# Optimization experiments

Measured on AMD Instinct MI355X. Metric: run time of the kernel, lower is better.

## Reference

```python
"""Interleaved hybrid decoder trunk: chunked causal spatial-gating MLP (gMLP) and multi-scale causal pooling mixer (PoolFormer), each layer wrapped in a macaron pair of half-step SwiGLU FFNs, with pre-RMSNorm and plain residual adds.

Inputs: x (BATCH, SEQ, D_MODEL) float32 plus per-layer parameters stacked over layers.
Output: (BATCH, SEQ, D_MODEL).
Layer i uses mixer A if i % 2 == 0, else mixer B.
"""
import jax, jax.numpy as jnp
from jax import lax

D_MODEL = 1024
BATCH = 16
SEQ = 2048
DEPTH = 2

N_MIXERS = 2
N_A_LAYERS = (DEPTH + 1) // 2
N_B_LAYERS = DEPTH // 2
D_FF = ((8 * D_MODEL // 3 + 127) // 128) * 128
CHUNK = 128
A_DIM = 2 * D_MODEL
A_HEADS = 8
A_HEAD_DIM = A_DIM // A_HEADS
POOL_WINDOWS = (2, 4, 8, 16)
B_GROUPS = len(POOL_WINDOWS)
B_DIM = D_MODEL
B_GROUP_DIM = B_DIM // B_GROUPS
EPS = 1e-6


def rmsnorm(x, g):
    xf = x.astype(jnp.float32)
    y = xf * lax.rsqrt(jnp.mean(xf * xf, axis=-1, keepdims=True) + EPS)
    return (y * g.astype(jnp.float32)).astype(x.dtype)


def swiglu(h, w_in, w_out):
    gate, up = jnp.split(h @ w_in, 2, axis=-1)
    return (jax.nn.silu(gate) * up) @ w_out


def chunked_sgu(h, w_in, v_norm, w_s, b_s, w_out):
    bsz, seq, _ = h.shape
    z = jax.nn.gelu(h @ w_in)
    u, v = jnp.split(z, 2, axis=-1)
    v = rmsnorm(v, v_norm)
    v = v.reshape(bsz, seq // CHUNK, CHUNK, A_HEADS, A_HEAD_DIM)
    causal = jnp.tril(jnp.ones((CHUNK, CHUNK), dtype=bool))
    ws = jnp.where(causal[None], w_s, jnp.zeros_like(w_s))
    gate = jnp.einsum('hts,bcshd->bcthd', ws, v) + b_s.T[None, None, :, :, None]
    gate = gate.reshape(bsz, seq, A_DIM)
    return (u * gate) @ w_out


def causal_mean(x, window):
    seq = x.shape[1]
    c = jnp.cumsum(x.astype(jnp.float32), axis=1)
    c_prev = jnp.pad(c, ((0, 0), (window, 0), (0, 0)))[:, :seq]
    cnt = jnp.minimum(jnp.arange(1, seq + 1), window).astype(jnp.float32)[None, :, None]
    return ((c - c_prev) / cnt).astype(x.dtype)


def pool_mixer(h, w_in, w_grp, scale, w_out):
    bsz, seq, _ = h.shape
    p = h @ w_in
    groups = jnp.split(p, B_GROUPS, axis=-1)
    pooled = jnp.stack([causal_mean(g, w) - g for g, w in zip(groups, POOL_WINDOWS)], axis=2)
    y = jnp.einsum('bsgc,gcd->bsgd', pooled, w_grp).reshape(bsz, seq, B_DIM)
    return (y * scale) @ w_out


def setup_inputs(seed: int = 0) -> dict:
    key = jax.random.key(seed)
    ks = jax.random.split(key, 16)
    f32 = jnp.float32
    nrm = lambda k, shape, fan_in: jax.random.normal(k, shape, f32) * (fan_in ** -0.5)
    gain = lambda k, shape: 1.0 + 0.02 * jax.random.normal(k, shape, f32)
    return {
        "x": jax.random.normal(ks[0], (BATCH, SEQ, D_MODEL), f32),
        "ffn_norm": gain(ks[1], (DEPTH, 2, D_MODEL)),
        "ffn_w_in": nrm(ks[2], (DEPTH, 2, D_MODEL, 2 * D_FF), D_MODEL),
        "ffn_w_out": nrm(ks[3], (DEPTH, 2, D_FF, D_MODEL), D_FF),
        "mix_norm": gain(ks[4], (DEPTH, D_MODEL)),
        "a_w_in": nrm(ks[5], (N_A_LAYERS, D_MODEL, 2 * A_DIM), D_MODEL),
        "a_v_norm": gain(ks[6], (N_A_LAYERS, A_DIM)),
        "a_w_s": nrm(ks[7], (N_A_LAYERS, A_HEADS, CHUNK, CHUNK), CHUNK),
        "a_b_s": 1.0 + 0.02 * jax.random.normal(ks[8], (N_A_LAYERS, A_HEADS, CHUNK), f32),
        "a_w_out": nrm(ks[9], (N_A_LAYERS, A_DIM, D_MODEL), A_DIM),
        "b_w_in": nrm(ks[10], (N_B_LAYERS, D_MODEL, B_DIM), D_MODEL),
        "b_w_grp": nrm(ks[11], (N_B_LAYERS, B_GROUPS, B_GROUP_DIM, B_GROUP_DIM), B_GROUP_DIM),
        "b_scale": gain(ks[12], (N_B_LAYERS, B_DIM)),
        "b_w_out": nrm(ks[13], (N_B_LAYERS, B_DIM, D_MODEL), B_DIM),
        "final_norm": gain(ks[14], (D_MODEL,)),
    }


def reference(x, ffn_norm, ffn_w_in, ffn_w_out, mix_norm, a_w_in, a_v_norm, a_w_s, a_b_s,
              a_w_out, b_w_in, b_w_grp, b_scale, b_w_out, final_norm):
    for i in range(DEPTH):
        x = x + 0.5 * swiglu(rmsnorm(x, ffn_norm[i, 0]), ffn_w_in[i, 0], ffn_w_out[i, 0])
        h = rmsnorm(x, mix_norm[i])
        j = i // N_MIXERS
        if i % N_MIXERS == 0:
            x = x + chunked_sgu(h, a_w_in[j], a_v_norm[j], a_w_s[j], a_b_s[j], a_w_out[j])
        else:
            x = x + pool_mixer(h, b_w_in[j], b_w_grp[j], b_scale[j], b_w_out[j])
        x = x + 0.5 * swiglu(rmsnorm(x, ffn_norm[i, 1]), ffn_w_in[i, 1], ffn_w_out[i, 1])
    return rmsnorm(x, final_norm)
```

## Files before the change

### kernel.hip

```cpp
#include <hip/hip_runtime.h>
#include <hip/hip_cooperative_groups.h>
#include <cstdio>
#include <cstdint>
namespace cg = cooperative_groups;
namespace pg8 {
#define PG8_LAS __attribute__((address_space(3)))
typedef unsigned short bf16_t;
typedef short bf16x8 __attribute__((ext_vector_type(8)));
typedef float f32x4 __attribute__((ext_vector_type(4)));
typedef unsigned u32x4 __attribute__((ext_vector_type(4)));
constexpr int BM = 256, BK = 64, HALF = 128, HTB = HALF * BK * 2  , STAGE_BYTES = 8 * HTB, NXCD = 8, WGM = 8;

__host__ __device__ __forceinline__ int lds_byte(int r, int c) { const int st = (r >> 4) * 2 + (c >> 5), rr = r & 15, cc = c & 31, ob = rr * 64 + cc * 2; return st * 1024 + (ob ^ (((ob >> 9) & 1) << 5)); }
__host__ __device__ __forceinline__ void stage_rc(int b, int& R, int& C) { const int st = b / 1024, sb = b % 1024, swz = sb ^ (((sb >> 9) & 1) << 5); R = (st >> 1) * 16 + swz / 64; C = (st & 1) * 32 + (swz % 64) / 2; }
__host__ __device__ __forceinline__ int perm32(int rho) { const int n = rho >> 4, i = rho & 15; return 8 * (i >> 2) + 4 * n + (i & 3); }

struct Unit { int pm, pn; };
struct Gemm { const bf16_t* A; const bf16_t* Bt; int M, N, K; };

struct StaticOrder {
    int nM, nN, nwg, G, c;
    __host__ __device__ void init(int M, int N, int G_, int c_) { nM = M / BM; nN = N / BM; nwg = nM * nN; G = G_; c = c_; }
    __host__ __device__ bool next(int i, Unit& u) const {
        const long L = (long)i * G + c; if (L >= nwg) return false;
        int wgid = (int)L; { const int q = nwg / NXCD, r = nwg % NXCD, xcd = wgid % NXCD, off = wgid / NXCD; wgid = (xcd < r ? xcd * (q + 1) : r * (q + 1) + (xcd - r) * q) + off; }
        const int nig = WGM * nN, gid = wgid / nig, fm = gid * WGM, gsz = (nM - fm) < WGM ? (nM - fm) : WGM;
        u.pm = fm + ((wgid % nig) % gsz); u.pn = (wgid % nig) / gsz; return true;
    }
    __device__ __forceinline__ void a_ready(const Unit&) const {}
    __device__ __forceinline__ void done(const Unit&) const {}
};

__device__ __forceinline__ unsigned cvt_pk_bf16(float lo, float hi) { unsigned r; asm volatile("v_cvt_pk_bf16_f32 %0, %1, %2" : "=v"(r) : "v"(lo), "v"(hi)); return r; }
constexpr float EPS = 1e-6f;
typedef float f32x2 __attribute__((ext_vector_type(2)));
__device__ __forceinline__ float rstd_row(const float* ssq4, int row, float inv_n) {
    const f32x4 p = *(const f32x4*)(ssq4 + (size_t)row * 4);
    return __builtin_amdgcn_rsqf(((p[0] + p[1]) + (p[2] + p[3])) * inv_n + EPS);
}
__device__ __forceinline__ float rstd_lds(const PG8_LAS float* R4, int lrow, float inv_n) {
    const f32x4 p = *(const PG8_LAS f32x4*)(R4 + lrow * 4);
    return __builtin_amdgcn_rsqf(((p[0] + p[1]) + (p[2] + p[3])) * inv_n + EPS);
}
__device__ __forceinline__ void rows_prefetch(const float* ssq4, PG8_LAS float* R4, const Unit& u, int wid, int lane) {
    if (wid < 4) __builtin_amdgcn_global_load_lds((const unsigned*)(ssq4 + (size_t)(u.pm * BM + wid * 64 + lane) * 4), (PG8_LAS unsigned*)(R4 + wid * 256), 16, 0, 0);
}
__device__ __forceinline__ float silu_f(float g) { return g * __builtin_amdgcn_rcpf(1.0f + __builtin_amdgcn_exp2f(g * -1.4426950408889634f)); }
__device__ __forceinline__ float gelu_f(float x) { const float t = x * (1.0f + 0.044715f * x * x); return x * __builtin_amdgcn_rcpf(1.0f + __builtin_amdgcn_exp2f(t * -2.3022082090378f)); }

struct EpiSwiGLU {
    static constexpr bool PERM = true, AFTER_DRAIN = false;
    bf16_t* H; int ldh; const float* ssq; PG8_LAS float* R4;
    __device__ __forceinline__ void prefetch(const Unit& u, int wid, int lane) const { rows_prefetch(ssq, R4, u, wid, lane); }
    __device__ __forceinline__ void operator()(const f32x4 (&acc)[2][2][4][2], const Unit& u, int wr, int wc, int fr, int fq) const {
        const int row0 = u.pm * BM + wr * 64 + fr, col0 = u.pn * HALF + wc * 32 + 8 * fq;
#pragma unroll
        for (int ai = 0; ai < 2; ++ai)
#pragma unroll
            for (int m = 0; m < 4; ++m) {
                const int r = row0 + ai * HALF + m * 16; const float rs = rstd_lds(R4, ai * HALF + wr * 64 + m * 16 + fr, 1.0f / 1024.0f);
                u32x4 w; const float cexp = rs * -1.4426950408889634f, rs2 = rs * rs;
#pragma unroll
                for (int n = 0; n < 2; ++n)
#pragma unroll
                    for (int h = 0; h < 2; ++h) { const f32x2 g = (f32x2){acc[ai][0][m][n][2 * h], acc[ai][0][m][n][2 * h + 1]}, up = (f32x2){acc[ai][1][m][n][2 * h], acc[ai][1][m][n][2 * h + 1]};
                        const f32x2 p = (g * up) * rs2, t = g * cexp; f32x2 e; e.x = __builtin_amdgcn_exp2f(t.x); e.y = __builtin_amdgcn_exp2f(t.y);
                        const f32x2 d = e + 1.0f; f32x2 rc; rc.x = __builtin_amdgcn_rcpf(d.x); rc.y = __builtin_amdgcn_rcpf(d.y); const f32x2 o = p * rc;
                        w[2 * n + h] = cvt_pk_bf16(o.x, o.y); }
                *(u32x4*)(H + (size_t)r * ldh + col0) = w;
            }
    }
};
template <int ACT> struct EpiAct {
    static constexpr bool PERM = true, AFTER_DRAIN = false;
    bf16_t* O0; bf16_t* O1; int ldc; int split; const float* ssq; float* ssqv; PG8_LAS float* P; PG8_LAS float* R4;
    __device__ __forceinline__ void prefetch(const Unit& u, int wid, int lane) const { rows_prefetch(ssq, R4, u, wid, lane); }
    __device__ __forceinline__ void operator()(const f32x4 (&acc)[2][2][4][2], const Unit& u, int wr, int wc, int fr, int fq) const {
        const int row0 = u.pm * BM + wr * 64 + fr; bf16_t* base = O0; int colt = u.pn * BM; bool isv = false;
        if (ACT == 1 && u.pn >= split) { base = O1; colt -= split * BM; isv = true; }
        const int col0 = colt + wc * 32 + 8 * fq;
#pragma unroll
        for (int ai = 0; ai < 2; ++ai)
#pragma unroll
            for (int m = 0; m < 4; ++m) {
                const int r = row0 + ai * HALF + m * 16; const float rs = rstd_lds(R4, ai * HALF + wr * 64 + m * 16 + fr, 1.0f / 1024.0f); float ss = 0.f;
#pragma unroll
                for (int bj = 0; bj < 2; ++bj) { u32x4 w; f32x2 sv = (f32x2){0.f, 0.f};
#pragma unroll
                    for (int n = 0; n < 2; ++n)
#pragma unroll
                        for (int h = 0; h < 2; ++h) { f32x2 x = (f32x2){acc[ai][bj][m][n][2 * h], acc[ai][bj][m][n][2 * h + 1]} * rs;
                            if (ACT == 1) { const f32x2 k = (x * x) * (0.044715f * -2.3022082090378f) + (-2.3022082090378f), t = k * x; f32x2 e; e.x = __builtin_amdgcn_exp2f(t.x); e.y = __builtin_amdgcn_exp2f(t.y);
                                const f32x2 d = e + 1.0f; f32x2 rc; rc.x = __builtin_amdgcn_rcpf(d.x); rc.y = __builtin_amdgcn_rcpf(d.y); x = x * rc; sv = sv + x * x; }
                            w[2 * n + h] = cvt_pk_bf16(x.x, x.y); }
                    if (ACT == 1) ss += sv.x + sv.y;
                    *(u32x4*)(base + (size_t)r * ldc + col0 + bj * HALF) = w; }
                if (ACT == 1 && isv) { ss += __shfl_xor(ss, 16); ss += __shfl_xor(ss, 32); if (fq == 0) P[(ai * HALF + wr * 64 + m * 16 + fr) * 4 + wc] = ss; }
            }
        if (ACT == 1 && isv) {
            asm volatile("s_waitcnt lgkmcnt(0)" ::: "memory"); __builtin_amdgcn_s_barrier(); asm volatile("" ::: "memory");
            const int t = threadIdx.x;
            if (t < 256) { const f32x4 p = *(const PG8_LAS f32x4*)(P + t * 4); ssqv[(size_t)(u.pm * BM + t) * 8 + (u.pn - split)] = (p[0] + p[1]) + (p[2] + p[3]); }
        }
    }
};
struct EpiRes {
    static constexpr bool PERM = true, AFTER_DRAIN = false;
    bf16_t* xb; float* ssq; float alpha; PG8_LAS float* P;
    __device__ __forceinline__ void prefetch(const Unit&, int, int) const {}
    __device__ __forceinline__ void operator()(const f32x4 (&acc)[2][2][4][2], const Unit& u, int wr, int wc, int fr, int fq) const {
        const int row0 = u.pm * BM + wr * 64 + fr, col0 = u.pn * BM + wc * 32 + 8 * fq;
        u32x4 xo[2][4][2];
#pragma unroll
        for (int ai = 0; ai < 2; ++ai)
#pragma unroll
            for (int m = 0; m < 4; ++m)
#pragma unroll
                for (int bj = 0; bj < 2; ++bj) xo[ai][m][bj] = *(const u32x4*)(xb + (size_t)(row0 + ai * HALF + m * 16) * 1024 + col0 + bj * HALF);
#pragma unroll
        for (int ai = 0; ai < 2; ++ai) {
#pragma unroll
            for (int m = 0; m < 4; ++m) {
                const size_t off = (size_t)(row0 + ai * HALF + m * 16) * 1024 + col0; f32x2 sv = (f32x2){0.f, 0.f};
#pragma unroll
                for (int bj = 0; bj < 2; ++bj) { u32x4 w;
#pragma unroll
                    for (int n = 0; n < 2; ++n)
#pragma unroll
                        for (int h = 0; h < 2; ++h) { const unsigned xw = xo[ai][m][bj][2 * n + h]; const f32x2 a = (f32x2){__uint_as_float(xw << 16), __uint_as_float(xw & 0xffff0000u)};
                            const f32x2 v = a + (f32x2){acc[ai][bj][m][n][2 * h], acc[ai][bj][m][n][2 * h + 1]} * alpha; sv = sv + v * v; w[2 * n + h] = cvt_pk_bf16(v.x, v.y); }
                    *(u32x4*)(xb + off + bj * HALF) = w; }
                float ss = sv.x + sv.y; ss += __shfl_xor(ss, 16); ss += __shfl_xor(ss, 32); if (fq == 0) P[(ai * HALF + wr * 64 + m * 16 + fr) * 4 + wc] = ss;
            }
        }
        asm volatile("s_waitcnt lgkmcnt(0)" ::: "memory"); __builtin_amdgcn_s_barrier(); asm volatile("" ::: "memory");
        const int t = threadIdx.x;
        if (t < 256) { const f32x4 p = *(const PG8_LAS f32x4*)(P + t * 4); ssq[(size_t)(u.pm * BM + t) * 4 + u.pn] = (p[0] + p[1]) + (p[2] + p[3]); }
    }
};

template <class Epi, class Sched, bool ALIGN_EPI = false, bool SP2 = false>
__device__ __forceinline__ void gemm_phase(PG8_LAS unsigned char* lds, const Gemm g, const Sched& S, const Epi& E) {
    int tid_ = threadIdx.x; asm volatile("" : "+v"(tid_));
    const int tid = tid_, wid = __builtin_amdgcn_readfirstlane(tid >> 6), lane = tid & 63, wr = wid >> 2, wc = wid & 3, fr = lane & 15, fq = lane >> 4;
    const int K = g.K, nt = K / BK;
    unsigned voffA[2], voffB[2];
#pragma unroll
    for (int i = 0; i < 2; ++i) { int R, C; stage_rc(tid * 16 + i * 8192, R, C); const int Rb = Epi::PERM ? ((R & ~31) + perm32(R & 31)) : R;
        voffA[i] = (unsigned)(R * K + C) * 2u; voffB[i] = (unsigned)(Rb * K + C) * 2u; }
    const size_t kstep = (size_t)(BK * 2);
    const size_t hstep = (size_t)HALF * K * 2;
    const size_t tstep = 2 * hstep;
    const unsigned ldsw = (unsigned)wid * 1024u;
    const int aoff = lds_byte(wr * 64 + fr, fq * 8), boff = lds_byte(wc * 32 + fr, fq * 8);
#define PG8_SA(b, h) (((b) * 2 + (h)) * HTB)
#define PG8_SB(b, h) ((4 + (b) * 2 + (h)) * HTB)
#define PG8_STAGE(bufoff, gbase, voff) do { _Pragma("unroll") for (int _i = 0; _i < 2; ++_i) \
        __builtin_amdgcn_global_load_lds((const unsigned*)((const char*)(gbase) + (voff)[_i]), (PG8_LAS unsigned*)(lds + (bufoff) + ldsw + _i * 8192), 16, 0, 0); } while (0)
#define PG8_LDA(dst, b, h) do { _Pragma("unroll") for (int m = 0; m < 4; ++m) _Pragma("unroll") for (int k = 0; k < 2; ++k) dst[m][k] = *(const PG8_LAS bf16x8*)(lds + PG8_SA(b, h) + aoff + m * 2048 + k * 1024); } while (0)
#define PG8_LDB(dst, b, h) do { _Pragma("unroll") for (int n = 0; n < 2; ++n) _Pragma("unroll") for (int k = 0; k < 2; ++k) dst[n][k] = *(const PG8_LAS bf16x8*)(lds + PG8_SB(b, h) + boff + n * 2048 + k * 1024); } while (0)
#define PG8_MMA(ai, bj, At, Bt) do { __builtin_amdgcn_s_setprio(1); _Pragma("unroll") for (int m = 0; m < 4; ++m) _Pragma("unroll") for (int n = 0; n < 2; ++n) _Pragma("unroll") for (int k = 0; k < 2; ++k) \
        acc[ai][bj][m][n] = __builtin_amdgcn_mfma_f32_16x16x32_bf16(Bt[n][k], At[m][k], acc[ai][bj][m][n], 0, 0, 0); __builtin_amdgcn_s_setprio(0); } while (0)
#define PG8_WAIT_V(n) asm volatile("s_waitcnt vmcnt(" #n ")" ::: "memory")
#define PG8_WAIT_L(n) asm volatile("s_waitcnt lgkmcnt(" #n ")" ::: "memory")
#define PG8_BAR __builtin_amdgcn_s_barrier()
#define PG8_SCHED __builtin_amdgcn_sched_barrier(0)
    Unit cur, nxt; int ui = 0;
    if (!S.next(0, cur)) return;
    f32x4 acc[2][2][4][2];
#pragma unroll
    for (int a = 0; a < 2; ++a)
#pragma unroll
        for (int b = 0; b < 2; ++b)
#pragma unroll
            for (int m = 0; m < 4; ++m)
#pragma unroll
                for (int n = 0; n < 2; ++n) acc[a][b][m][n] = (f32x4){0.f, 0.f, 0.f, 0.f};
    bf16x8 At[4][2], B0[2][2], B1[2][2];
    const char* cA = (const char*)g.A + (size_t)cur.pm * tstep; const char* cB = (const char*)g.Bt + (size_t)cur.pn * tstep;
    S.a_ready(cur);
    if constexpr (SP2) {
        PG8_STAGE(PG8_SB(0, 0), cB, voffB); PG8_STAGE(PG8_SB(0, 1), cB + hstep, voffB); PG8_STAGE(PG8_SA(0, 0), cA, voffA); PG8_STAGE(PG8_SA(0, 1), cA + hstep, voffA);
        if (wr == 1) PG8_BAR;
        PG8_WAIT_V(2); PG8_BAR;
        PG8_STAGE(PG8_SB(1, 0), cB + kstep, voffB); PG8_STAGE(PG8_SA(1, 0), cA + kstep, voffA); PG8_STAGE(PG8_SB(1, 1), cB + hstep + kstep, voffB);
        PG8_WAIT_V(6); PG8_BAR;
    } else {
        PG8_STAGE(PG8_SB(0, 0), cB, voffB); PG8_STAGE(PG8_SA(0, 0), cA, voffA); PG8_STAGE(PG8_SB(0, 1), cB + hstep, voffB); PG8_STAGE(PG8_SA(0, 1), cA + hstep, voffA);
        if (wr == 1) PG8_BAR;
        PG8_WAIT_V(4); PG8_BAR;
        PG8_STAGE(PG8_SB(1, 0), cB + kstep, voffB); PG8_STAGE(PG8_SA(1, 0), cA + kstep, voffA); PG8_STAGE(PG8_SB(1, 1), cB + hstep + kstep, voffB);
        PG8_WAIT_V(6); PG8_BAR;
    }
    for (;;) {
        const bool has_next = S.next(ui + 1, nxt);
        const char* nA = has_next ? (const char*)g.A + (size_t)nxt.pm * tstep : cA; const char* nB = has_next ? (const char*)g.Bt + (size_t)nxt.pn * tstep : cB;
        for (int t = 0; t < nt; t += 2) {
            const bool last = (t == nt - 2);
            const char* a1 = cA + (size_t)(t + 1) * kstep;
            const char* a2 = last ? nA : cA + (size_t)(t + 2) * kstep; const char* b2 = last ? nB : cB + (size_t)(t + 2) * kstep;
            const char* a3 = a2 + kstep; const char* b3 = b2 + kstep;
            if (last && has_next) S.a_ready(nxt);
            if (last) E.prefetch(cur, wid, lane);
            if constexpr (SP2) {
            PG8_LDB(B0, 0, 0); PG8_LDB(B1, 0, 1); PG8_SCHED; PG8_LDA(At, 0, 0); PG8_STAGE(PG8_SA(1, 1), a1 + hstep, voffA);
            PG8_WAIT_V(8); PG8_WAIT_L(0); PG8_BAR; PG8_MMA(0, 0, At, B0); PG8_MMA(0, 1, At, B1); PG8_BAR; PG8_SCHED;
            PG8_LDA(At, 0, 1); PG8_STAGE(PG8_SB(0, 0), b2, voffB); PG8_STAGE(PG8_SB(0, 1), b2 + hstep, voffB); PG8_STAGE(PG8_SA(0, 0), a2, voffA);
            PG8_WAIT_V(8); PG8_WAIT_L(0); PG8_BAR; PG8_MMA(1, 0, At, B0); PG8_MMA(1, 1, At, B1); PG8_BAR; PG8_SCHED;
            PG8_LDB(B0, 1, 0); PG8_LDB(B1, 1, 1); PG8_SCHED; PG8_LDA(At, 1, 0); PG8_STAGE(PG8_SA(0, 1), a2 + hstep, voffA);
            PG8_WAIT_V(8); PG8_WAIT_L(0); PG8_BAR; PG8_MMA(0, 0, At, B0); PG8_MMA(0, 1, At, B1); PG8_BAR; PG8_SCHED;
            PG8_LDA(At, 1, 1); PG8_STAGE(PG8_SB(1, 0), b3, voffB); PG8_STAGE(PG8_SB(1, 1), b3 + hstep, voffB); PG8_STAGE(PG8_SA(1, 0), a3, voffA);
            PG8_WAIT_V(8); PG8_WAIT_L(0); PG8_BAR; PG8_MMA(1, 0, At, B0); PG8_MMA(1, 1, At, B1); PG8_BAR; PG8_SCHED;
            } else {
            PG8_LDB(B0, 0, 0); PG8_SCHED; PG8_LDA(At, 0, 0); PG8_STAGE(PG8_SA(1, 1), a1 + hstep, voffA);
            PG8_WAIT_L(8); PG8_BAR; PG8_WAIT_L(0); PG8_MMA(0, 0, At, B0); PG8_BAR; PG8_SCHED;
            PG8_LDB(B1, 0, 1); PG8_STAGE(PG8_SB(0, 0), b2, voffB);
            PG8_BAR; PG8_WAIT_L(0); PG8_MMA(0, 1, At, B1); PG8_BAR;
            PG8_LDA(At, 0, 1); PG8_STAGE(PG8_SA(0, 0), a2, voffA);
            PG8_BAR; PG8_WAIT_L(0); PG8_MMA(1, 0, At, B0); PG8_BAR; PG8_SCHED;
            PG8_STAGE(PG8_SB(0, 1), b2 + hstep, voffB);
            PG8_WAIT_V(6); PG8_BAR; PG8_MMA(1, 1, At, B1); PG8_BAR;
            PG8_LDB(B0, 1, 0); PG8_SCHED; PG8_LDA(At, 1, 0); PG8_STAGE(PG8_SA(0, 1), a2 + hstep, voffA);
            PG8_WAIT_L(8); PG8_BAR; PG8_WAIT_L(0); PG8_MMA(0, 0, At, B0); PG8_BAR; PG8_SCHED;
            PG8_LDB(B1, 1, 1); PG8_STAGE(PG8_SB(1, 0), b3, voffB);
            PG8_BAR; PG8_WAIT_L(0); PG8_MMA(0, 1, At, B1); PG8_BAR;
            PG8_LDA(At, 1, 1); PG8_STAGE(PG8_SA(1, 0), a3, voffA);
            PG8_BAR; PG8_WAIT_L(0); PG8_MMA(1, 0, At, B0); PG8_BAR; PG8_SCHED;
            PG8_STAGE(PG8_SB(1, 1), b3 + hstep, voffB);
            PG8_WAIT_V(6); PG8_BAR; PG8_MMA(1, 1, At, B1); PG8_BAR;
            }
        }
        if constexpr (ALIGN_EPI) { if (wr == 0) PG8_BAR; }
        if constexpr (!Epi::AFTER_DRAIN) { E(acc, cur, wr, wc, fr, fq); S.done(cur); }
        if (!has_next) break;
#pragma unroll
        for (int a = 0; a < 2; ++a)
#pragma unroll
            for (int b = 0; b < 2; ++b)
#pragma unroll
                for (int m = 0; m < 4; ++m)
#pragma unroll
                    for (int n = 0; n < 2; ++n) acc[a][b][m][n] = (f32x4){0.f, 0.f, 0.f, 0.f};
        cur = nxt; cA = nA; cB = nB; ++ui;
        if constexpr (ALIGN_EPI) { if (wr == 1) PG8_BAR; }
    }
    PG8_WAIT_V(0);
    if constexpr (!ALIGN_EPI) { if (wr == 0) PG8_BAR; }
    PG8_BAR;
    if constexpr (Epi::AFTER_DRAIN) { E.fused(acc, cur, wr, wc, fr, fq, lds, wid, lane); S.done(cur); }
#undef PG8_SA
#undef PG8_SB
#undef PG8_STAGE
#undef PG8_LDA
#undef PG8_LDB
#undef PG8_MMA
#undef PG8_WAIT_V
#undef PG8_WAIT_L
#undef PG8_BAR
#undef PG8_SCHED
}
}

namespace mk {
#define LAS __attribute__((address_space(3)))
typedef unsigned short bf16;
typedef float f32x4 __attribute__((ext_vector_type(4)));
typedef unsigned u32x4 __attribute__((ext_vector_type(4)));
typedef unsigned u32x2 __attribute__((ext_vector_type(2)));
typedef short bf16x8 __attribute__((ext_vector_type(8)));
constexpr int NWAVES = 8, NT = NWAVES * 64;
constexpr int T = 32768, SEQ = 2048, D = 1024, FF = 2816, AD = 2048, CH = 128, NH = 8;
constexpr float EPS = 1e-6f;
constexpr size_t MiB = 1u << 20;
constexpr size_t WS_CTL = 0;
constexpr size_t WS_SSQ = 1 * MiB;
constexpr size_t WS_SSQV = 2 * MiB;
constexpr size_t WS_WFI = 4 * MiB, WFI_SZ = 11 * MiB;
constexpr size_t WS_WFO = 48 * MiB, WFO_SZ = 5 * MiB + MiB / 2;
constexpr size_t WS_WAI = 70 * MiB;
constexpr size_t WS_WAO = 78 * MiB;
constexpr size_t WS_WBI = 82 * MiB;
constexpr size_t WS_WBC = 84 * MiB;
constexpr size_t WS_XB = 96 * MiB;
constexpr size_t WS_R = 160 * MiB;
constexpr size_t WS_END = 416 * MiB;
constexpr int RING_BYTES = 131072, P_OFF = RING_BYTES, MISC_OFF = RING_BYTES + 8192, LDS_BYTES = RING_BYTES + 8192 + 256;

__device__ __forceinline__ float bf2f(unsigned short b) { return __uint_as_float(((unsigned)b) << 16); }
__device__ __forceinline__ float bflo(unsigned w) { return __uint_as_float(w << 16); }
__device__ __forceinline__ float bfhi(unsigned w) { return __uint_as_float(w & 0xffff0000u); }
__device__ __forceinline__ unsigned pk2(float lo, float hi) { return pg8::cvt_pk_bf16(lo, hi); }
__device__ __forceinline__ float wave_sum(float v) {
#pragma unroll
    for (int o = 1; o < 64; o <<= 1) v += __shfl_xor(v, o);
    return v;
}
#define LDS_WAIT() asm volatile("s_waitcnt lgkmcnt(0)" ::: "memory")

__device__ __forceinline__ void tr_block(const float* W, int ldw, int K, int c0, int k0, bf16* WT, int r0, const float* ks, LAS float* scr, int lane) {
    float v[32];
    const float* src = W + (size_t)(k0 + (lane >> 5)) * ldw + c0 + (lane & 31);
#pragma unroll
    for (int i = 0; i < 32; ++i) v[i] = src[(size_t)(2 * i) * ldw];
    const int c = lane & 7;
    f32x4 s0 = (f32x4){1.f, 1.f, 1.f, 1.f}, s1 = s0;
    if (ks) { s0 = *(const f32x4*)(ks + k0 + 8 * c); s1 = *(const f32x4*)(ks + k0 + 8 * c + 4); }
#pragma unroll
    for (int i = 0; i < 32; ++i) scr[(2 * i + (lane >> 5)) * 33 + (lane & 31)] = v[i];
    LDS_WAIT(); asm volatile("" ::: "memory");
#pragma unroll
    for (int j = 0; j < 4; ++j) { const int n = (lane >> 3) + 8 * j; const LAS float* s = scr + (8 * c) * 33 + n;
        u32x4 o; o[0] = pk2(s[0 * 33] * s0[0], s[1 * 33] * s0[1]); o[1] = pk2(s[2 * 33] * s0[2], s[3 * 33] * s0[3]); o[2] = pk2(s[4 * 33] * s1[0], s[5 * 33] * s1[1]); o[3] = pk2(s[6 * 33] * s1[2], s[7 * 33] * s1[3]);
        *(u32x4*)(WT + (size_t)(r0 + n) * K + k0 + 8 * c) = o; }
    LDS_WAIT(); asm volatile("" ::: "memory");
}

struct Args { const float* in[15]; float* out; unsigned char* ws; };

__device__ __forceinline__ void prepass(const Args& a, LAS unsigned char* lds, int G, int bid) {
    const int tid = threadIdx.x, lane = tid & 63, wave = tid >> 6;
    LAS float* scr = (LAS float*)(lds + wave * 16384);
    const int gw = bid * NWAVES + wave, NGW = G * NWAVES;
    unsigned char* ws = a.ws;
    const float* ffn_norm = a.in[1]; const float* ffn_w_in = a.in[2]; const float* ffn_w_out = a.in[3]; const float* mix_norm = a.in[4];
    const float* a_w_in = a.in[5]; const float* a_w_out = a.in[9]; const float* b_w_in = a.in[10];
    constexpr int I_FI = (D / 64) * (2 * FF / 32), I_FO = (FF / 64) * (D / 32), I_AI = (D / 64) * (2 * AD / 32), I_AO = (AD / 64) * (D / 32), I_BI = (D / 64) * (D / 32);
    constexpr int NITEMS = 4 * I_FI + 4 * I_FO + I_AI + I_AO + I_BI;
    for (int it = gw; it < NITEMS; it += NGW) {
        int r = it;
        if (r < 4 * I_FI) { const int q = r / I_FI; r -= q * I_FI; const int nblk = 2 * FF / 32, kb = r / nblk, nb = r % nblk, n0 = nb * 32;
            const int pn = n0 >> 8, bj = (n0 >> 7) & 1, i0 = n0 & 127, c0 = (bj ? FF : 0) + 128 * pn + i0;
            tr_block(ffn_w_in + (size_t)q * D * 2 * FF, 2 * FF, D, c0, kb * 64, (bf16*)(ws + WS_WFI + q * WFI_SZ), n0, ffn_norm + q * D, scr, lane); continue; }
        r -= 4 * I_FI;
        if (r < 4 * I_FO) { const int q = r / I_FO; r -= q * I_FO; const int nblk = D / 32, kb = r / nblk, nb = r % nblk;
            tr_block(ffn_w_out + (size_t)q * FF * D, D, FF, nb * 32, kb * 64, (bf16*)(ws + WS_WFO + q * WFO_SZ), nb * 32, nullptr, scr, lane); continue; }
        r -= 4 * I_FO;
        if (r < I_AI) { const int nblk = 2 * AD / 32, kb = r / nblk, nb = r % nblk; tr_block(a_w_in, 2 * AD, D, nb * 32, kb * 64, (bf16*)(ws + WS_WAI), nb * 32, mix_norm, scr, lane); continue; }
        r -= I_AI;
        if (r < I_AO) { const int nblk = D / 32, kb = r / nblk, nb = r % nblk; tr_block(a_w_out, D, AD, nb * 32, kb * 64, (bf16*)(ws + WS_WAO), nb * 32, nullptr, scr, lane); continue; }
        r -= I_AO;
        { const int nblk = D / 32, kb = r / nblk, nb = r % nblk; tr_block(b_w_in, D, D, nb * 32, kb * 64, (bf16*)(ws + WS_WBI), nb * 32, mix_norm + D, scr, lane); }
    }
    { const float* w_grp = a.in[11]; const float* b_scale = a.in[12]; const float* b_w_out = a.in[13]; bf16* WT = (bf16*)(ws + WS_WBC);
      for (int gid = bid * NT + tid; gid < 1024 * 128; gid += G * NT) {
          const int n = gid & 1023, k0 = __builtin_amdgcn_readfirstlane((gid >> 10) * 8), g = k0 >> 8, c0 = k0 & 255;
          float acc[8];
#pragma unroll
          for (int j = 0; j < 8; ++j) acc[j] = 0.f;
          const float* gp = w_grp + ((size_t)g * 256 + c0) * 256;
          for (int d = 0; d < 256; d += 16) { float w[16];
#pragma unroll
              for (int u = 0; u < 16; ++u) w[u] = b_w_out[(size_t)(g * 256 + d + u) * D + n];
#pragma unroll
              for (int u = 0; u < 16; ++u) w[u] *= b_scale[g * 256 + d + u];
#pragma unroll
              for (int j = 0; j < 8; ++j)
#pragma unroll
                  for (int u = 0; u < 16; ++u) acc[j] += gp[j * 256 + d + u] * w[u]; }
          u32x4 o; o[0] = pk2(acc[0], acc[1]); o[1] = pk2(acc[2], acc[3]); o[2] = pk2(acc[4], acc[5]); o[3] = pk2(acc[6], acc[7]);
          *(u32x4*)(WT + (size_t)n * D + k0) = o; } }
    { const float* x = a.in[0]; bf16* xb = (bf16*)(ws + WS_XB); float* ssq = (float*)(ws + WS_SSQ);
      for (int m0 = gw * 4; m0 < T; m0 += NGW * 4) { f32x4 v[4][4]; float s[4];
#pragma unroll
          for (int r = 0; r < 4; ++r)
#pragma unroll
              for (int j = 0; j < 4; ++j) v[r][j] = ((const f32x4*)(x + (size_t)(m0 + r) * D) + lane)[64 * j];
#pragma unroll
          for (int r = 0; r < 4; ++r) { float t = 0.f;
#pragma unroll
              for (int j = 0; j < 4; ++j) t += (v[r][j][0] * v[r][j][0] + v[r][j][1] * v[r][j][1]) + (v[r][j][2] * v[r][j][2] + v[r][j][3] * v[r][j][3]);
              s[r] = wave_sum(t); }
#pragma unroll
          for (int r = 0; r < 4; ++r) { u32x2* o8 = (u32x2*)(xb + (size_t)(m0 + r) * D) + lane;
#pragma unroll
              for (int j = 0; j < 4; ++j) { u32x2 o; o[0] = pk2(v[r][j][0], v[r][j][1]); o[1] = pk2(v[r][j][2], v[r][j][3]); o8[64 * j] = o; }
              if (lane == 0) *(f32x4*)(ssq + (size_t)(m0 + r) * 4) = (f32x4){s[r], 0.f, 0.f, 0.f}; } } }
}

__device__ __forceinline__ void sgu_phase(LAS unsigned char* lds, bf16* U, const bf16* V, const float* ssqv, const float* vnorm, const float* wsp, const float* bsp, int G, int bid) {
    int tid_ = threadIdx.x; asm volatile("" : "+v"(tid_));
    const int tid = tid_, lane = tid & 63, w = __builtin_amdgcn_readfirstlane(tid >> 6);
    constexpr int VSTR = 516, WSTR = 272;
    LAS unsigned char* Vt = lds; LAS unsigned char* Wl = lds + 128 * VSTR; LAS float* RS = (LAS float*)(lds + 128 * VSTR + 128 * WSTR);
    constexpr int NITEMS = (T / CH) * NH;
    const int d0 = (tid & 31) * 8, srow = tid >> 5;
    int cur_head = -1; float gsc[8]; u32x4 vreg[8];
    int it = bid; if (it >= NITEMS) return;
    const int tl = lane & 15, q4 = lane >> 4;
    u32x4 ureg[8];
    { const int chunk = it >> 3, h = it & 7;
#pragma unroll
      for (int j = 0; j < 8; ++j) vreg[j] = *(const u32x4*)(V + (size_t)(chunk * CH + srow + 16 * j) * AD + h * 256 + d0);
#pragma unroll
      for (int tb = 0; tb < 8; ++tb) ureg[tb] = *(const u32x4*)(U + (size_t)(chunk * CH + tl + 16 * tb) * AD + h * 256 + 32 * w + 8 * q4); }
    for (; it < NITEMS; it += G) {
        const int chunk = it >> 3, h = it & 7;
        if (h != cur_head) {
            if (cur_head >= 0) __syncthreads();
            for (int q = tid; q < 2048; q += NT) { const int t = q >> 4, s0 = (q & 15) * 8; const float* src = wsp + ((size_t)h * CH + t) * CH + s0;
                f32x4 a = *(const f32x4*)src, b = *(const f32x4*)(src + 4);
#pragma unroll
                for (int e = 0; e < 4; ++e) { if (s0 + e > t) a[e] = 0.f; if (s0 + 4 + e > t) b[e] = 0.f; }
                u32x4 o; o[0] = pk2(a[0], a[1]); o[1] = pk2(a[2], a[3]); o[2] = pk2(b[0], b[1]); o[3] = pk2(b[2], b[3]);
                *(LAS u32x4*)(Wl + t * WSTR + s0 * 2) = o; }
#pragma unroll
            for (int e = 0; e < 8; ++e) gsc[e] = vnorm[h * 256 + d0 + e];
            cur_head = h;
        }
        if (tid < CH) { const float* p = ssqv + (size_t)(chunk * CH + tid) * 8; const f32x4 p0 = *(const f32x4*)p, p1 = *(const f32x4*)(p + 4);
            RS[tid] = __builtin_amdgcn_rsqf((((p0[0] + p0[1]) + (p0[2] + p0[3])) + ((p1[0] + p1[1]) + (p1[2] + p1[3]))) * (1.0f / AD) + EPS); }
        __syncthreads();
#pragma unroll
        for (int j = 0; j < 8; ++j) { const int s = srow + 16 * j; const float rs = RS[s]; const u32x4 v = vreg[j]; LAS unsigned* dst = (LAS unsigned*)(Vt + s * VSTR + d0 * 2);
#pragma unroll
            for (int i = 0; i < 4; ++i) dst[i] = pk2(bflo(v[i]) * rs * gsc[2 * i], bfhi(v[i]) * rs * gsc[2 * i + 1]); }
        __syncthreads();
        bf16* ubase = U + (size_t)(chunk * CH + tl) * AD + h * 256 + 32 * w + 8 * q4;
        u32x4 unext[8];
        { const int nx = it + G; if (nx < NITEMS) { const int nchunk = nx >> 3, nh = nx & 7;
#pragma unroll
            for (int j = 0; j < 8; ++j) vreg[j] = *(const u32x4*)(V + (size_t)(nchunk * CH + srow + 16 * j) * AD + nh * 256 + d0);
#pragma unroll
            for (int tb = 0; tb < 8; ++tb) unext[tb] = *(const u32x4*)(U + (size_t)(nchunk * CH + tl + 16 * tb) * AD + nh * 256 + 32 * w + 8 * q4); }
          else {
#pragma unroll
            for (int tb = 0; tb < 8; ++tb) unext[tb] = ureg[tb]; } }
        bf16x8 af[2][4];
#pragma unroll
        for (int db = 0; db < 2; ++db)
#pragma unroll
            for (int kb = 0; kb < 4; ++kb) { const LAS unsigned char* p = Vt + (32 * kb + 8 * q4) * VSTR + (32 * w + 8 * (tl >> 2) + 4 * db + (tl & 3)) * 2; u32x4 f;
#pragma unroll
                for (int e = 0; e < 4; ++e) f[e] = (unsigned)*(const LAS unsigned short*)(p + (2 * e) * VSTR) | ((unsigned)*(const LAS unsigned short*)(p + (2 * e + 1) * VSTR) << 16);
                af[db][kb] = __builtin_bit_cast(bf16x8, f); }
#pragma unroll
        for (int tb = 0; tb < 8; ++tb) {
            f32x4 c0 = (f32x4){0.f, 0.f, 0.f, 0.f}, c1 = (f32x4){0.f, 0.f, 0.f, 0.f};
#pragma unroll
            for (int kb = 0; kb <= (tb >> 1); ++kb) { const bf16x8 bfr = *(const LAS bf16x8*)(Wl + (16 * tb + tl) * WSTR + (32 * kb + 8 * q4) * 2);
                c0 = __builtin_amdgcn_mfma_f32_16x16x32_bf16(af[0][kb], bfr, c0, 0, 0, 0); c1 = __builtin_amdgcn_mfma_f32_16x16x32_bf16(af[1][kb], bfr, c1, 0, 0, 0); }
            const float bias = bsp[h * CH + 16 * tb + tl]; const u32x4 uu = ureg[tb]; u32x4 o;
            o[0] = pk2(bflo(uu[0]) * (c0[0] + bias), bfhi(uu[0]) * (c0[1] + bias)); o[1] = pk2(bflo(uu[1]) * (c0[2] + bias), bfhi(uu[1]) * (c0[3] + bias));
            o[2] = pk2(bflo(uu[2]) * (c1[0] + bias), bfhi(uu[2]) * (c1[1] + bias)); o[3] = pk2(bflo(uu[3]) * (c1[2] + bias), bfhi(uu[3]) * (c1[3] + bias));
            *(u32x4*)(ubase + (size_t)(16 * tb) * AD) = o;
        }
#pragma unroll
        for (int tb = 0; tb < 8; ++tb) ureg[tb] = unext[tb];
        __syncthreads();
    }
}

__device__ __forceinline__ void pool_phase(const bf16* Pm, bf16* Q, int G, int bid) {
    constexpr int RUN = 32;
    for (int gid = bid * NT + threadIdx.x; gid < (T / RUN) * (D / 8); gid += G * NT) {
        const int c8 = gid & 127, run = gid >> 7, t0 = run * RUN, pos0 = t0 & (SEQ - 1), w = 2 << (c8 >> 5);
        const bf16* src = Pm + (size_t)t0 * D + c8 * 8; bf16* dst = Q + (size_t)t0 * D + c8 * 8;
        float sum[8];
#pragma unroll
        for (int e = 0; e < 8; ++e) sum[e] = 0.f;
        for (int j = 1; j < w; ++j) if (pos0 - j >= 0) { const u32x4 v = *(const u32x4*)(src - (size_t)j * D);
#pragma unroll
            for (int i = 0; i < 4; ++i) { sum[2 * i] += bflo(v[i]); sum[2 * i + 1] += bfhi(v[i]); } }
#pragma unroll 4
        for (int t = 0; t < RUN; ++t) { const int pos = pos0 + t; const u32x4 v = *(const u32x4*)(src + (size_t)t * D); float cur[8];
#pragma unroll
            for (int i = 0; i < 4; ++i) { cur[2 * i] = bflo(v[i]); cur[2 * i + 1] = bfhi(v[i]); }
            const float inv = 1.0f / (float)(pos + 1 < w ? pos + 1 : w); u32x4 o;
#pragma unroll
            for (int e = 0; e < 8; ++e) sum[e] += cur[e];
#pragma unroll
            for (int i = 0; i < 4; ++i) o[i] = pk2(sum[2 * i] * inv - cur[2 * i], sum[2 * i + 1] * inv - cur[2 * i + 1]);
            *(u32x4*)(dst + (size_t)t * D) = o;
            if (pos - w + 1 >= 0) { const u32x4 ov = *(const u32x4*)(src + (ptrdiff_t)(t - w + 1) * D);
#pragma unroll
                for (int i = 0; i < 4; ++i) { sum[2 * i] -= bflo(ov[i]); sum[2 * i + 1] -= bfhi(ov[i]); } } }
    }
}

__device__ __forceinline__ void final_phase(float* out, const bf16* xb, const float* ssq, const float* gfin, int G, int bid) {
    const int lane = threadIdx.x & 63, gw = bid * NWAVES + (threadIdx.x >> 6), NGW = G * NWAVES;
    f32x4 g[4];
#pragma unroll
    for (int j = 0; j < 4; ++j) g[j] = *((const f32x4*)gfin + 2 * lane + 128 * (j >> 1) + (j & 1));
    for (int m0 = gw * 4; m0 < T; m0 += NGW * 4) { u32x4 v[4][2]; float rs[4];
#pragma unroll
        for (int r = 0; r < 4; ++r) { v[r][0] = ((const u32x4*)(xb + (size_t)(m0 + r) * D))[lane]; v[r][1] = ((const u32x4*)(xb + (size_t)(m0 + r) * D))[lane + 64]; rs[r] = pg8::rstd_row(ssq, m0 + r, 1.0f / D); }
#pragma unroll
        for (int r = 0; r < 4; ++r) { f32x4* o = (f32x4*)(out + (size_t)(m0 + r) * D);
#pragma unroll
            for (int q = 0; q < 2; ++q) { const u32x4 w = v[r][q];
                o[2 * lane + 128 * q] = (f32x4){bflo(w[0]), bfhi(w[0]), bflo(w[1]), bfhi(w[1])} * rs[r] * g[2 * q];
                o[2 * lane + 128 * q + 1] = (f32x4){bflo(w[2]), bfhi(w[2]), bflo(w[3]), bfhi(w[3])} * rs[r] * g[2 * q + 1]; } } }
}

#define XB_TMO      128
#define XB_XCNT(j)  (256  + 64 * (j))
#define XB_XSUB(j)  (1280 + 64 * (j))
#define XB_XGEN(j)  (2304 + 64 * (j))
#define XB_TOP      3328
#define XB_TOPGEN   3392
#define XCD_BAR_WORDS 3456
#define XB_SPIN_CAP (1u << 18)

__device__ __forceinline__ unsigned xb_ld(unsigned* p)              { return __hip_atomic_load(p, __ATOMIC_RELAXED, __HIP_MEMORY_SCOPE_AGENT); }
__device__ __forceinline__ unsigned xb_add(unsigned* p, unsigned v) { return __hip_atomic_fetch_add(p, v, __ATOMIC_RELAXED, __HIP_MEMORY_SCOPE_AGENT); }
__device__ __forceinline__ unsigned xb_xcc_id() { return (unsigned)__builtin_amdgcn_s_getreg((3 << 11) | 20) & 0xFu; }
#define XB_SPIN(cond, bar) do { unsigned _sp = 0; while (cond) { __builtin_amdgcn_s_sleep(1); \
    if ((++_sp & 255u) == 0u) { if (xb_ld(&(bar)[XB_TMO])) break; if (_sp > XB_SPIN_CAP) { atomicAdd(&(bar)[XB_TMO], 1u); break; } } } } while (0)

struct XcdBarrier {
    unsigned* bar; unsigned x;
    volatile LAS unsigned* st;
};

__device__ __forceinline__ XcdBarrier xcd_barrier_post(unsigned* bar, volatile LAS unsigned* st) {
    XcdBarrier b; b.bar = bar; b.x = xb_xcc_id(); b.st = st;
    if (threadIdx.x == 0) (void)xb_add(&bar[XB_XCNT(b.x)], 1u);
    return b;
}
__device__ __forceinline__ void xcd_barrier_complete(unsigned* bar, unsigned x, unsigned& nloc, unsigned& nx) {
    const unsigned G = gridDim.x * gridDim.y * gridDim.z;
    unsigned sum, cnt, mine, sp = 0u;
    for (;;) {
        sum = 0u; cnt = 0u; mine = 0u;
#pragma unroll
        for (unsigned j = 0; j < 16; ++j) { const unsigned c = xb_ld(&bar[XB_XCNT(j)]); sum += c; cnt += (c > 0u) ? 1u : 0u; mine = (j == x) ? c : mine; }
        if (sum == G) break;
        __builtin_amdgcn_s_sleep(1);
        if ((++sp & 255u) == 0u) { if (xb_ld(&bar[XB_TMO])) break; if (sp > XB_SPIN_CAP) { atomicAdd(&bar[XB_TMO], 1u); break; } }
    }
    nloc = mine > 0u ? mine : 1u; nx = cnt > 0u ? cnt : 1u;
}

__device__ __forceinline__ void xcd_barrier(const XcdBarrier& b) {
    asm volatile("s_waitcnt vmcnt(0)" ::: "memory");
    __syncthreads();
    if (threadIdx.x == 0) {
        unsigned* bar = b.bar;
        __builtin_amdgcn_s_waitcnt(0);
        unsigned nloc = b.st[0], nx = b.st[1];
        if (nloc == 0u) { xcd_barrier_complete(bar, b.x, nloc, nx); b.st[0] = nloc; b.st[1] = nx; }
        const unsigned old = xb_add(&bar[XB_XSUB(b.x)], 1u);
        const unsigned gen = old / nloc;
        if (old + 1u == (gen + 1u) * nloc) {
            __builtin_amdgcn_fence(__ATOMIC_RELEASE, "agent");
            asm volatile("s_waitcnt vmcnt(0)" ::: "memory");
            const unsigned og = xb_add(&bar[XB_TOP], 1u);
            const unsigned tg = og / nx;
            if (og + 1u == (tg + 1u) * nx) xb_add(&bar[XB_TOPGEN], 1u);
            else XB_SPIN(xb_ld(&bar[XB_TOPGEN]) == tg, bar);
            __builtin_amdgcn_fence(__ATOMIC_ACQUIRE, "agent");
            xb_add(&bar[XB_XGEN(b.x)], 1u);
            asm volatile("s_waitcnt vmcnt(0)" ::: "memory");
        } else {
            XB_SPIN(xb_ld(&bar[XB_XGEN(b.x)]) == gen, bar);
            __builtin_amdgcn_fence(__ATOMIC_ACQUIRE, "agent");
            asm volatile("s_waitcnt vmcnt(0)" ::: "memory");
        }
    }
    __syncthreads();
}

__device__ __forceinline__ const Args* kargs() { auto p = __builtin_amdgcn_kernarg_segment_ptr(); asm volatile("" : "+s"(p)); return (const Args*)p; }
#define MK_COMMON() const Args* ka = kargs(); unsigned char* ws = ka->ws; const int G = gridDim.x, bid = blockIdx.x; LAS unsigned char* lds = (LAS unsigned char*)lds_raw; PG8_LAS float* P = (PG8_LAS float*)(lds + P_OFF); (void)P
extern __shared__ __attribute__((aligned(16))) unsigned char lds_raw[];
template <int Q> __device__ __forceinline__ void ph_ffn_in() { MK_COMMON();
    pg8::Gemm g{(const bf16*)(ws + WS_XB), (const bf16*)(ws + WS_WFI + Q * WFI_SZ), T, 2 * FF, D}; pg8::StaticOrder S; S.init(T, 2 * FF, G, bid);
    pg8::EpiSwiGLU E{(bf16*)(ws + WS_R), FF, (const float*)(ws + WS_SSQ), P + 1024}; pg8::gemm_phase<pg8::EpiSwiGLU, pg8::StaticOrder, true, true>(lds, g, S, E); }
template <int Q> __device__ __forceinline__ void ph_ffn_out() { MK_COMMON();
    pg8::Gemm g{(const bf16*)(ws + WS_R), (const bf16*)(ws + WS_WFO + Q * WFO_SZ), T, D, FF}; pg8::StaticOrder S; S.init(T, D, G, bid);
    pg8::EpiRes E{(bf16*)(ws + WS_XB), (float*)(ws + WS_SSQ), 0.5f, P}; pg8::gemm_phase<pg8::EpiRes, pg8::StaticOrder, true, true>(lds, g, S, E); }
__device__ __forceinline__ void ph_a_in() { MK_COMMON();
    pg8::Gemm g{(const bf16*)(ws + WS_XB), (const bf16*)(ws + WS_WAI), T, 2 * AD, D}; pg8::StaticOrder S; S.init(T, 2 * AD, G, bid);
    pg8::EpiAct<1> E{(bf16*)(ws + WS_R), (bf16*)(ws + WS_R + 128 * MiB), AD, AD / 256, (const float*)(ws + WS_SSQ), (float*)(ws + WS_SSQV), P, P + 1024}; pg8::gemm_phase<pg8::EpiAct<1>, pg8::StaticOrder, true, true>(lds, g, S, E); }
__device__ __forceinline__ void ph_sgu() { MK_COMMON();
    sgu_phase(lds, (bf16*)(ws + WS_R), (const bf16*)(ws + WS_R + 128 * MiB), (const float*)(ws + WS_SSQV), ka->in[6], ka->in[7], ka->in[8], G, bid); }
template <int MIX> __device__ __forceinline__ void ph_mix_out() { MK_COMMON();
    pg8::Gemm g{(const bf16*)(ws + WS_R + (MIX ? 64 * MiB : 0)), (const bf16*)(ws + (MIX ? WS_WBC : WS_WAO)), T, D, MIX ? D : AD}; pg8::StaticOrder S; S.init(T, D, G, bid);
    pg8::EpiRes E{(bf16*)(ws + WS_XB), (float*)(ws + WS_SSQ), 1.0f, P}; pg8::gemm_phase<pg8::EpiRes, pg8::StaticOrder, true, true>(lds, g, S, E); }
__device__ __forceinline__ void ph_b_in() { MK_COMMON();
    pg8::Gemm g{(const bf16*)(ws + WS_XB), (const bf16*)(ws + WS_WBI), T, D, D}; pg8::StaticOrder S; S.init(T, D, G, bid);
    pg8::EpiAct<0> E{(bf16*)(ws + WS_R), (bf16*)(ws + WS_R), D, 0, (const float*)(ws + WS_SSQ), nullptr, P, P + 1024}; pg8::gemm_phase<pg8::EpiAct<0>, pg8::StaticOrder, true, true>(lds, g, S, E); }
__device__ __forceinline__ void ph_pool() { MK_COMMON(); pool_phase((const bf16*)(ws + WS_R), (bf16*)(ws + WS_R + 64 * MiB), G, bid); }
__device__ __forceinline__ void ph_final() { MK_COMMON(); final_phase(ka->out, (const bf16*)(ws + WS_XB), (const float*)(ws + WS_SSQ), ka->in[14], G, bid); }
__device__ __forceinline__ void ph_pre() { MK_COMMON(); prepass(*ka, lds, G, bid); }

__device__ __forceinline__ void seam_barrier() {
    const Args* ka = kargs(); XcdBarrier b; b.bar = (unsigned*)(ka->ws + WS_CTL); b.x = xb_xcc_id(); b.st = (volatile LAS unsigned*)((LAS unsigned char*)lds_raw + MISC_OFF);
    xcd_barrier(b);
}
template <int LO, int HI> __global__ void __launch_bounds__(NT, 2) fwd_megakernel(Args args) {
    cg::grid_group grid = cg::this_grid();
    { volatile LAS unsigned* st = (volatile LAS unsigned*)((LAS unsigned char*)lds_raw + MISC_OFF); if (threadIdx.x < 64) st[threadIdx.x] = 0u;
      if (blockIdx.x == 0) { unsigned* bar = (unsigned*)(args.ws + WS_CTL); for (int i = threadIdx.x; i < XCD_BAR_WORDS; i += NT) __hip_atomic_store(bar + i, 0u, __ATOMIC_RELAXED, __HIP_MEMORY_SCOPE_AGENT);
          asm volatile("s_waitcnt vmcnt(0)" ::: "memory"); }
      __syncthreads(); }
#define PH(k, call) do { if constexpr (LO <= (k) && (k) < HI) { call; if constexpr ((k) + 1 < HI) { if constexpr ((k) == LO) { grid.sync(); const Args* ka = kargs(); unsigned* bar = (unsigned*)(ka->ws + WS_CTL); \
        if (threadIdx.x == 0) (void)xb_add(&bar[XB_XCNT(xb_xcc_id())], 1u); } else seam_barrier(); } } } while (0)
    PH(0, ph_pre());
    PH(1, ph_ffn_in<0>());  PH(2, ph_ffn_out<0>());
    PH(3, ph_a_in());       PH(4, ph_sgu());          PH(5, ph_mix_out<0>());
    PH(6, ph_ffn_in<1>());  PH(7, ph_ffn_out<1>());
    PH(8, ph_ffn_in<2>());  PH(9, ph_ffn_out<2>());
    PH(10, ph_b_in());      PH(11, ph_pool());        PH(12, ph_mix_out<1>());
    PH(13, ph_ffn_in<3>()); PH(14, ph_ffn_out<3>());
    PH(15, ph_final());
#undef PH
}
constexpr int N_PHASES = 16;
}

extern "C" void kernel_launch(void* const* d_in, const int* in_sizes, int n_in, void* d_out, int out_size, void* d_ws, size_t ws_size, hipStream_t stream) {
    static int grid = 0;
    if (grid == 0) {
        if (n_in != 15 || in_sizes[0] != mk::T * mk::D || out_size != mk::T * mk::D || ws_size < mk::WS_END) { fprintf(stderr, "kernel_launch: unexpected shapes (n_in %d, in0 %d, out %d, ws %zu)\n", n_in, n_in > 0 ? in_sizes[0] : -1, out_size, ws_size); grid = -1; return; }
        int dev = 0, cus = 0, per_cu = 0;
        if (hipGetDevice(&dev) != hipSuccess || hipDeviceGetAttribute(&cus, hipDeviceAttributeMultiprocessorCount, dev) != hipSuccess) { grid = -1; return; }
        if (hipFuncSetAttribute((const void*)mk::fwd_megakernel<0, mk::N_PHASES>, hipFuncAttributeMaxDynamicSharedMemorySize, mk::LDS_BYTES) != hipSuccess) { fprintf(stderr, "kernel_launch: hipFuncSetAttribute failed\n"); grid = -1; return; }
        if (hipOccupancyMaxActiveBlocksPerMultiprocessor(&per_cu, (const void*)mk::fwd_megakernel<0, mk::N_PHASES>, mk::NT, mk::LDS_BYTES) != hipSuccess || per_cu < 1) { fprintf(stderr, "kernel_launch: occupancy query says %d\n", per_cu); per_cu = 1; }
        (void)hipGetLastError();
        grid = cus;
    }
    if (grid < 0) return;
    mk::Args a{};
    for (int i = 0; i < 15; ++i) a.in[i] = (const float*)d_in[i];
    a.out = (float*)d_out; a.ws = (unsigned char*)d_ws;
    void* kargs[] = {&a};
    hipError_t e = hipLaunchCooperativeKernel((const void*)mk::fwd_megakernel<0, mk::N_PHASES>, dim3(grid), dim3(mk::NT), kargs, mk::LDS_BYTES, stream);
    if (e != hipSuccess) fprintf(stderr, "kernel_launch: cooperative launch failed: %s (grid %d)\n", hipGetErrorString(e), grid);
}
```

Before: 2.682 ms.

## Batch loads ahead of use in epilogues, SGU norm prefetch, and pool phase

Hoists the per-row rstd LDS reads out of the SwiGLU and activation epilogue loops. Narrows the residual epilogue's register-held x tile to one half at a time to reduce register pressure. Prefetches the next chunk's v sum-of-squares alongside the V prefetch in the SGU phase. Rewrites the pool phase to issue all history and sliding-window loads in unrolled batches with branchless masking and restrict pointers. Together these aim to raise memory-level parallelism and hide load latency, at the cost of more registers and some redundant clamped loads.

```diff
diff --git a/kernel.hip b/kernel.hip
--- a/kernel.hip
+++ b/kernel.hip
@@ -54,11 +54,16 @@
     __device__ __forceinline__ void prefetch(const Unit& u, int wid, int lane) const { rows_prefetch(ssq, R4, u, wid, lane); }
     __device__ __forceinline__ void operator()(const f32x4 (&acc)[2][2][4][2], const Unit& u, int wr, int wc, int fr, int fq) const {
         const int row0 = u.pm * BM + wr * 64 + fr, col0 = u.pn * HALF + wc * 32 + 8 * fq;
+        float rsv[2][4];
 #pragma unroll
         for (int ai = 0; ai < 2; ++ai)
 #pragma unroll
+            for (int m = 0; m < 4; ++m) rsv[ai][m] = rstd_lds(R4, ai * HALF + wr * 64 + m * 16 + fr, 1.0f / 1024.0f);
+#pragma unroll
+        for (int ai = 0; ai < 2; ++ai)
+#pragma unroll
             for (int m = 0; m < 4; ++m) {
-                const int r = row0 + ai * HALF + m * 16; const float rs = rstd_lds(R4, ai * HALF + wr * 64 + m * 16 + fr, 1.0f / 1024.0f);
+                const int r = row0 + ai * HALF + m * 16; const float rs = rsv[ai][m];
                 u32x4 w; const float cexp = rs * -1.4426950408889634f, rs2 = rs * rs;
 #pragma unroll
                 for (int n = 0; n < 2; ++n)
@@ -79,11 +84,16 @@
         const int row0 = u.pm * BM + wr * 64 + fr; bf16_t* base = O0; int colt = u.pn * BM; bool isv = false;
         if (ACT == 1 && u.pn >= split) { base = O1; colt -= split * BM; isv = true; }
         const int col0 = colt + wc * 32 + 8 * fq;
+        float rsv[2][4];
 #pragma unroll
         for (int ai = 0; ai < 2; ++ai)
 #pragma unroll
+            for (int m = 0; m < 4; ++m) rsv[ai][m] = rstd_lds(R4, ai * HALF + wr * 64 + m * 16 + fr, 1.0f / 1024.0f);
+#pragma unroll
+        for (int ai = 0; ai < 2; ++ai)
+#pragma unroll
             for (int m = 0; m < 4; ++m) {
-                const int r = row0 + ai * HALF + m * 16; const float rs = rstd_lds(R4, ai * HALF + wr * 64 + m * 16 + fr, 1.0f / 1024.0f); float ss = 0.f;
+                const int r = row0 + ai * HALF + m * 16; const float rs = rsv[ai][m]; float ss = 0.f;
 #pragma unroll
                 for (int bj = 0; bj < 2; ++bj) { u32x4 w; f32x2 sv = (f32x2){0.f, 0.f};
 #pragma unroll
@@ -110,15 +120,13 @@
     __device__ __forceinline__ void prefetch(const Unit&, int, int) const {}
     __device__ __forceinline__ void operator()(const f32x4 (&acc)[2][2][4][2], const Unit& u, int wr, int wc, int fr, int fq) const {
         const int row0 = u.pm * BM + wr * 64 + fr, col0 = u.pn * BM + wc * 32 + 8 * fq;
-        u32x4 xo[2][4][2];
-#pragma unroll
-        for (int ai = 0; ai < 2; ++ai)
+#pragma unroll
+        for (int ai = 0; ai < 2; ++ai) {
+            u32x4 xo[4][2];
 #pragma unroll
             for (int m = 0; m < 4; ++m)
 #pragma unroll
-                for (int bj = 0; bj < 2; ++bj) xo[ai][m][bj] = *(const u32x4*)(xb + (size_t)(row0 + ai * HALF + m * 16) * 1024 + col0 + bj * HALF);
-#pragma unroll
-        for (int ai = 0; ai < 2; ++ai) {
+                for (int bj = 0; bj < 2; ++bj) xo[m][bj] = *(const u32x4*)(xb + (size_t)(row0 + ai * HALF + m * 16) * 1024 + col0 + bj * HALF);
 #pragma unroll
             for (int m = 0; m < 4; ++m) {
                 const size_t off = (size_t)(row0 + ai * HALF + m * 16) * 1024 + col0; f32x2 sv = (f32x2){0.f, 0.f};
@@ -127,11 +135,12 @@
 #pragma unroll
                     for (int n = 0; n < 2; ++n)
 #pragma unroll
-                        for (int h = 0; h < 2; ++h) { const unsigned xw = xo[ai][m][bj][2 * n + h]; const f32x2 a = (f32x2){__uint_as_float(xw << 16), __uint_as_float(xw & 0xffff0000u)};
+                        for (int h = 0; h < 2; ++h) { const unsigned xw = xo[m][bj][2 * n + h]; const f32x2 a = (f32x2){__uint_as_float(xw << 16), __uint_as_float(xw & 0xffff0000u)};
                             const f32x2 v = a + (f32x2){acc[ai][bj][m][n][2 * h], acc[ai][bj][m][n][2 * h + 1]} * alpha; sv = sv + v * v; w[2 * n + h] = cvt_pk_bf16(v.x, v.y); }
                     *(u32x4*)(xb + off + bj * HALF) = w; }
                 float ss = sv.x + sv.y; ss += __shfl_xor(ss, 16); ss += __shfl_xor(ss, 32); if (fq == 0) P[(ai * HALF + wr * 64 + m * 16 + fr) * 4 + wc] = ss;
             }
+            asm volatile("" ::: "memory");
         }
         asm volatile("s_waitcnt lgkmcnt(0)" ::: "memory"); __builtin_amdgcn_s_barrier(); asm volatile("" ::: "memory");
         const int t = threadIdx.x;
@@ -387,7 +396,8 @@
     int cur_head = -1; float gsc[8]; u32x4 vreg[8];
     int it = bid; if (it >= NITEMS) return;
     const int tl = lane & 15, q4 = lane >> 4;
-    u32x4 ureg[8];
+    u32x4 ureg[8]; f32x4 sq0 = (f32x4){0.f, 0.f, 0.f, 0.f}, sq1 = sq0;
+    if (tid < CH) { const float* p = ssqv + (size_t)((it >> 3) * CH + tid) * 8; sq0 = *(const f32x4*)p; sq1 = *(const f32x4*)(p + 4); }
     { const int chunk = it >> 3, h = it & 7;
 #pragma unroll
       for (int j = 0; j < 8; ++j) vreg[j] = *(const u32x4*)(V + (size_t)(chunk * CH + srow + 16 * j) * AD + h * 256 + d0);
@@ -407,8 +417,7 @@
             for (int e = 0; e < 8; ++e) gsc[e] = vnorm[h * 256 + d0 + e];
             cur_head = h;
         }
-        if (tid < CH) { const float* p = ssqv + (size_t)(chunk * CH + tid) * 8; const f32x4 p0 = *(const f32x4*)p, p1 = *(const f32x4*)(p + 4);
-            RS[tid] = __builtin_amdgcn_rsqf((((p0[0] + p0[1]) + (p0[2] + p0[3])) + ((p1[0] + p1[1]) + (p1[2] + p1[3]))) * (1.0f / AD) + EPS); }
+        if (tid < CH) RS[tid] = __builtin_amdgcn_rsqf((((sq0[0] + sq0[1]) + (sq0[2] + sq0[3])) + ((sq1[0] + sq1[1]) + (sq1[2] + sq1[3]))) * (1.0f / AD) + EPS);
         __syncthreads();
 #pragma unroll
         for (int j = 0; j < 8; ++j) { const int s = srow + 16 * j; const float rs = RS[s]; const u32x4 v = vreg[j]; LAS unsigned* dst = (LAS unsigned*)(Vt + s * VSTR + d0 * 2);
@@ -418,6 +427,7 @@
         bf16* ubase = U + (size_t)(chunk * CH + tl) * AD + h * 256 + 32 * w + 8 * q4;
         u32x4 unext[8];
         { const int nx = it + G; if (nx < NITEMS) { const int nchunk = nx >> 3, nh = nx & 7;
+            if (tid < CH) { const float* p = ssqv + (size_t)(nchunk * CH + tid) * 8; sq0 = *(const f32x4*)p; sq1 = *(const f32x4*)(p + 4); }
 #pragma unroll
             for (int j = 0; j < 8; ++j) vreg[j] = *(const u32x4*)(V + (size_t)(nchunk * CH + srow + 16 * j) * AD + nh * 256 + d0);
 #pragma unroll
@@ -450,7 +460,7 @@
     }
 }
 
-__device__ __forceinline__ void pool_phase(const bf16* Pm, bf16* Q, int G, int bid) {
+__device__ __forceinline__ void pool_phase(const bf16* __restrict__ Pm, bf16* __restrict__ Q, int G, int bid) {
     constexpr int RUN = 32;
     for (int gid = bid * NT + threadIdx.x; gid < (T / RUN) * (D / 8); gid += G * NT) {
         const int c8 = gid & 127, run = gid >> 7, t0 = run * RUN, pos0 = t0 & (SEQ - 1), w = 2 << (c8 >> 5);
@@ -458,22 +468,33 @@
         float sum[8];
 #pragma unroll
         for (int e = 0; e < 8; ++e) sum[e] = 0.f;
-        for (int j = 1; j < w; ++j) if (pos0 - j >= 0) { const u32x4 v = *(const u32x4*)(src - (size_t)j * D);
-#pragma unroll
-            for (int i = 0; i < 4; ++i) { sum[2 * i] += bflo(v[i]); sum[2 * i + 1] += bfhi(v[i]); } }
-#pragma unroll 4
-        for (int t = 0; t < RUN; ++t) { const int pos = pos0 + t; const u32x4 v = *(const u32x4*)(src + (size_t)t * D); float cur[8];
-#pragma unroll
-            for (int i = 0; i < 4; ++i) { cur[2 * i] = bflo(v[i]); cur[2 * i + 1] = bfhi(v[i]); }
-            const float inv = 1.0f / (float)(pos + 1 < w ? pos + 1 : w); u32x4 o;
-#pragma unroll
-            for (int e = 0; e < 8; ++e) sum[e] += cur[e];
-#pragma unroll
-            for (int i = 0; i < 4; ++i) o[i] = pk2(sum[2 * i] * inv - cur[2 * i], sum[2 * i + 1] * inv - cur[2 * i + 1]);
-            *(u32x4*)(dst + (size_t)t * D) = o;
-            if (pos - w + 1 >= 0) { const u32x4 ov = *(const u32x4*)(src + (ptrdiff_t)(t - w + 1) * D);
-#pragma unroll
-                for (int i = 0; i < 4; ++i) { sum[2 * i] -= bflo(ov[i]); sum[2 * i + 1] -= bfhi(ov[i]); } } }
+        { u32x4 hv[15];
+#pragma unroll
+          for (int j = 1; j < 16; ++j) { const int jj = j <= pos0 ? j : pos0; hv[j - 1] = *(const u32x4*)(src - (size_t)jj * D); }
+#pragma unroll
+          for (int j = 1; j < 16; ++j) { const float m = (j < w && j <= pos0) ? 1.0f : 0.0f;
+#pragma unroll
+              for (int i = 0; i < 4; ++i) { sum[2 * i] += m * bflo(hv[j - 1][i]); sum[2 * i + 1] += m * bfhi(hv[j - 1][i]); } } }
+        for (int tb = 0; tb < RUN; tb += 8) {
+            u32x4 cv[8], ov[8];
+#pragma unroll
+            for (int t = 0; t < 8; ++t) { cv[t] = *(const u32x4*)(src + (size_t)(tb + t) * D);
+                const int back = tb + t - w + 1, bb = (pos0 + back >= 0) ? back : -pos0;
+                ov[t] = *(const u32x4*)(src + (ptrdiff_t)bb * D); }
+#pragma unroll
+            for (int t = 0; t < 8; ++t) { const int pos = pos0 + tb + t; float cur[8];
+#pragma unroll
+                for (int i = 0; i < 4; ++i) { cur[2 * i] = bflo(cv[t][i]); cur[2 * i + 1] = bfhi(cv[t][i]); }
+                const float inv = 1.0f / (float)(pos + 1 < w ? pos + 1 : w); u32x4 o;
+#pragma unroll
+                for (int e = 0; e < 8; ++e) sum[e] += cur[e];
+#pragma unroll
+                for (int i = 0; i < 4; ++i) o[i] = pk2(sum[2 * i] * inv - cur[2 * i], sum[2 * i + 1] * inv - cur[2 * i + 1]);
+                *(u32x4*)(dst + (size_t)(tb + t) * D) = o;
+                const float m = (pos - w + 1 >= 0) ? 1.0f : 0.0f;
+#pragma unroll
+                for (int i = 0; i < 4; ++i) { sum[2 * i] -= m * bflo(ov[t][i]); sum[2 * i + 1] -= m * bfhi(ov[t][i]); } }
+        }
     }
 }
 
```

Measured after the change: 2.669 ms, median of 2. No clear change (-0.5%).
